# Optimization experiments

Hardware: AMD Instinct MI355X
Metric: run time of the kernel (lower is better)

## Reference

```python
"""Hybrid decoder block: parallel head groups (Hymba-style) of RetNet chunkwise retention and S5 diagonal state-space mixing, then a squared-ReLU MLP, with Gemma-2 sandwich RMSNorm.

Inputs : x (BATCH, SEQ, D_MODEL) float32 plus learned parameters (leading DEPTH axis).
Output : (BATCH, SEQ, D_MODEL).
"""
import math
import jax, jax.numpy as jnp
from jax import lax

D_MODEL = 1024
BATCH = 4
SEQ = 8192
DEPTH = 1

D_MIX = D_MODEL
RET_WIDTH = D_MIX // 2
RET_HEADS = 4
RET_HEAD_DIM = RET_WIDTH // RET_HEADS
RET_CHUNK = 128
ROPE_BASE = 10000.0
SSM_WIDTH = D_MIX - RET_WIDTH
SSM_GROUP = 16
SSM_GROUPS = SSM_WIDTH // SSM_GROUP
SSM_STATE = 64
DT_MIN = 1e-3
DT_MAX = 1e-1
D_FF = 4 * D_MODEL
NORM_EPS = 1e-6
IN_COLS = 4 * RET_WIDTH + SSM_WIDTH


def rmsnorm(x, g):
    xf = x.astype(jnp.float32)
    y = xf * lax.rsqrt(jnp.mean(xf * xf, axis=-1, keepdims=True) + NORM_EPS) * g.astype(jnp.float32)
    return y.astype(x.dtype)


def rope(x):
    L, d = x.shape[1], x.shape[-1]
    half = d // 2
    inv_freq = ROPE_BASE ** (-jnp.arange(half, dtype=jnp.float32) / half)
    ang = jnp.arange(L, dtype=jnp.float32)[:, None] * inv_freq[None, :]
    cos = jnp.cos(ang)[None, :, None, :]
    sin = jnp.sin(ang)[None, :, None, :]
    x1, x2 = x[..., :half], x[..., half:]
    return jnp.concatenate([x1 * cos - x2 * sin, x1 * sin + x2 * cos], axis=-1)


def retention_chunkwise(q, k, v):
    """Multi-scale retention, chunkwise-recurrent form. q,k,v: (B, L, H, d) float32."""
    B, L, H, d = q.shape
    C = RET_CHUNK
    nc = L // C
    log_gamma = jnp.log(1.0 - jnp.exp(jnp.linspace(math.log(1.0 / 32), math.log(1.0 / 512), H))).astype(jnp.float32)
    q = q.reshape(B, nc, C, H, d)
    k = k.reshape(B, nc, C, H, d)
    v = v.reshape(B, nc, C, H, d)
    idx = jnp.arange(C, dtype=jnp.float32)
    diff = idx[:, None] - idx[None, :]
    decay = jnp.where(diff[None] >= 0, jnp.exp(jnp.maximum(diff, 0.0)[None] * log_gamma[:, None, None]), 0.0)
    s = jnp.einsum('bnihk,bnjhk->bnhij', q, k) * decay[None, None]
    inner = jnp.einsum('bnhij,bnjhd->bnihd', s, v)
    zeta = jnp.exp((C - 1 - idx)[None, :] * log_gamma[:, None])
    S = jnp.einsum('bnjhk,bnjhd,hj->bnhkd', k, v, zeta)
    g_chunk = jnp.exp(C * log_gamma)[None, :, None, None]

    def step(R, S_i):
        return g_chunk * R + S_i, R

    R0 = jnp.zeros((B, H, d, d), jnp.float32)
    _, R_prev = lax.scan(step, R0, jnp.moveaxis(S, 1, 0))
    R_prev = jnp.moveaxis(R_prev, 0, 1)
    xi = jnp.exp((idx + 1.0)[None, :] * log_gamma[:, None])
    cross = jnp.einsum('bnihk,bnhkd,hi->bnihd', q, R_prev, xi)
    return (inner + cross).reshape(B, L, H, d)


def head_groupnorm(y, g):
    mu = jnp.mean(y, axis=-1, keepdims=True)
    var = jnp.mean(jnp.square(y - mu), axis=-1, keepdims=True)
    yn = (y - mu) * lax.rsqrt(var + NORM_EPS)
    return yn * g.astype(jnp.float32).reshape(RET_HEADS, RET_HEAD_DIM)


def s5_scan(u, lam_re, lam_im, log_dt, b_re, b_im, c_re, c_im, d_skip):
    """S5 diagonal complex SSM, MIMO per channel group. u: (B, L, SSM_WIDTH) -> (B, L, SSM_WIDTH) float32."""
    B, L, _ = u.shape
    uf = u.astype(jnp.float32).reshape(B, L, SSM_GROUPS, SSM_GROUP)
    lam = lax.complex(jnp.minimum(lam_re.astype(jnp.float32), -1e-4), lam_im.astype(jnp.float32))
    dt = jnp.exp(log_dt.astype(jnp.float32))[:, None]
    lam_bar = jnp.exp(lam * dt)
    b_c = lax.complex(b_re.astype(jnp.float32), b_im.astype(jnp.float32))
    b_bar = ((lam_bar - 1.0) / lam)[:, :, None] * b_c
    bu = jnp.einsum('blgc,gpc->blgp', uf.astype(jnp.complex64), b_bar)
    a = jnp.broadcast_to(lam_bar, bu.shape)

    def combine(e1, e2):
        a1, x1 = e1
        a2, x2 = e2
        return a2 * a1, a2 * x1 + x2

    _, states = lax.associative_scan(combine, (a, bu), axis=1)
    c_c = lax.complex(c_re.astype(jnp.float32), c_im.astype(jnp.float32))
    y = jnp.real(jnp.einsum('blgp,gcp->blgc', states, c_c))
    y = y + d_skip.astype(jnp.float32).reshape(SSM_GROUPS, SSM_GROUP) * uf
    return y.reshape(B, L, SSM_WIDTH)


def setup_inputs(seed: int = 0) -> dict:
    key = jax.random.key(seed)
    ks = jax.random.split(key, 20)
    f32 = jnp.float32
    nrm = lambda k, shape, scale: (jax.random.normal(k, shape, f32) * scale)
    gain = lambda k, shape: 1.0 + 0.02 * jax.random.normal(k, shape, f32)
    x = jax.random.normal(ks[0], (BATCH, SEQ, D_MODEL), f32)
    lam_im_base = math.pi * jnp.arange(SSM_STATE, dtype=f32)
    return {
        "x": x,
        "norm_mix_pre": gain(ks[1], (DEPTH, D_MODEL)),
        "norm_mix_post": gain(ks[2], (DEPTH, D_MODEL)),
        "w_in": nrm(ks[3], (DEPTH, D_MODEL, IN_COLS), D_MODEL ** -0.5),
        "ret_gn_gain": gain(ks[4], (DEPTH, RET_WIDTH)),
        "ssm_lambda_re": -0.5 + 0.01 * jax.random.normal(ks[5], (DEPTH, SSM_GROUPS, SSM_STATE), f32),
        "ssm_lambda_im": lam_im_base + 0.01 * jax.random.normal(ks[6], (DEPTH, SSM_GROUPS, SSM_STATE), f32),
        "ssm_log_dt": jax.random.uniform(ks[7], (DEPTH, SSM_GROUPS), f32, math.log(DT_MIN), math.log(DT_MAX)),
        "ssm_b_re": nrm(ks[8], (DEPTH, SSM_GROUPS, SSM_STATE, SSM_GROUP), (2 * SSM_GROUP) ** -0.5),
        "ssm_b_im": nrm(ks[9], (DEPTH, SSM_GROUPS, SSM_STATE, SSM_GROUP), (2 * SSM_GROUP) ** -0.5),
        "ssm_c_re": nrm(ks[10], (DEPTH, SSM_GROUPS, SSM_GROUP, SSM_STATE), (2 * SSM_STATE) ** -0.5),
        "ssm_c_im": nrm(ks[11], (DEPTH, SSM_GROUPS, SSM_GROUP, SSM_STATE), (2 * SSM_STATE) ** -0.5),
        "ssm_d": nrm(ks[12], (DEPTH, SSM_WIDTH), 1.0),
        "w_glu": nrm(ks[13], (DEPTH, SSM_WIDTH, 2 * SSM_WIDTH), SSM_WIDTH ** -0.5),
        "w_out": nrm(ks[14], (DEPTH, D_MIX, D_MODEL), D_MIX ** -0.5),
        "norm_mlp_pre": gain(ks[15], (DEPTH, D_MODEL)),
        "norm_mlp_post": gain(ks[16], (DEPTH, D_MODEL)),
        "w_ff1": nrm(ks[17], (DEPTH, D_MODEL, D_FF), D_MODEL ** -0.5),
        "w_ff2": nrm(ks[18], (DEPTH, D_FF, D_MODEL), D_FF ** -0.5),
    }


def reference(x, norm_mix_pre, norm_mix_post, w_in, ret_gn_gain, ssm_lambda_re, ssm_lambda_im,
              ssm_log_dt, ssm_b_re, ssm_b_im, ssm_c_re, ssm_c_im, ssm_d, w_glu, w_out,
              norm_mlp_pre, norm_mlp_post, w_ff1, w_ff2):
    B, L, _ = x.shape
    for i in range(DEPTH):
        h = rmsnorm(x, norm_mix_pre[i])
        proj = h @ w_in[i]
        q, k, v, gate, u = jnp.split(proj, [RET_WIDTH, 2 * RET_WIDTH, 3 * RET_WIDTH, 4 * RET_WIDTH], axis=-1)
        heads = lambda t: t.astype(jnp.float32).reshape(B, L, RET_HEADS, RET_HEAD_DIM)
        qh = rope(heads(q))
        kh = rope(heads(k)) * (RET_HEAD_DIM ** -0.5)
        vh = heads(v)
        y_ret = head_groupnorm(retention_chunkwise(qh, kh, vh), ret_gn_gain[i]).reshape(B, L, RET_WIDTH)
        y_ret = (jax.nn.silu(gate.astype(jnp.float32)) * y_ret).astype(x.dtype)

        y_ssm = jax.nn.gelu(s5_scan(u, ssm_lambda_re[i], ssm_lambda_im[i], ssm_log_dt[i], ssm_b_re[i],
                                    ssm_b_im[i], ssm_c_re[i], ssm_c_im[i], ssm_d[i])).astype(x.dtype)
        glu_a, glu_b = jnp.split(y_ssm @ w_glu[i], 2, axis=-1)
        y_ssm = glu_a * jax.nn.sigmoid(glu_b)

        mix = jnp.concatenate([y_ret, y_ssm], axis=-1) @ w_out[i]
        x = x + rmsnorm(mix, norm_mix_post[i])

        h = rmsnorm(x, norm_mlp_pre[i])
        m = jnp.square(jax.nn.relu(h @ w_ff1[i])) @ w_ff2[i]
        x = x + rmsnorm(m, norm_mlp_post[i])
    return x
```

## Files before the change

kernel.hip:

```cpp
#include <hip/hip_runtime.h>
#include <hip/hip_cooperative_groups.h>
#include <cstdio>
namespace cg = cooperative_groups;

#ifndef N_LAUNCH_PER_PHASE
#define N_LAUNCH_PER_PHASE 0
#endif

#ifndef PROBE_P4_PART
#define PROBE_P4_PART 0
#endif
#ifndef PROBE_DUP
#define PROBE_DUP 0
#endif
#define REPS(k) (1 + ((PROBE_DUP >> (k)) & 1))
#define LAS __attribute__((address_space(3)))
typedef unsigned short bf16_t;
typedef short bf16x8 __attribute__((ext_vector_type(8)));
typedef float f32x4 __attribute__((ext_vector_type(4)));
typedef float f32x2 __attribute__((ext_vector_type(2)));
typedef unsigned u32x4 __attribute__((ext_vector_type(4)));
typedef unsigned u32x2 __attribute__((ext_vector_type(2)));

constexpr int T = 32768, SEQ = 8192, DM = 1024, NIN = 2560, DFF = 4096;
constexpr float EPS = 1e-6f;
constexpr int NPHASE = 11;

constexpr size_t MiB = 1u << 20;
constexpr size_t WS_WIN = 1 * MiB, WS_WGLU = 6 * MiB, WS_WOUT = 7 * MiB, WS_WFF1 = 9 * MiB, WS_WFF2 = 17 * MiB;
constexpr size_t WS_ROPE = 25 * MiB, WS_TW = 29 * MiB, WS_W1S = 49 * MiB, WS_SS = 53 * MiB, WS_SS2 = 55 * MiB, WS_HINC = 57 * MiB;
constexpr size_t WS_XN = 80 * MiB;
constexpr size_t WS_QB = 144 * MiB, WS_KB = 176 * MiB, WS_VB = 208 * MiB, WS_GB = 240 * MiB, WS_AU = 272 * MiB;
constexpr size_t WS_SST = 440 * MiB, WS_RTB = 376 * MiB, WS_YSSM = 408 * MiB;
constexpr size_t WS_YMIX = 312 * MiB;
constexpr size_t WS_HID = 144 * MiB;
constexpr size_t WS_MIXB = 400 * MiB;
constexpr size_t WS_MB = 80 * MiB;

constexpr int LDS_BYTES = 147456;
constexpr int TS = 272;
constexpr int TILE_B = 128 * TS;
// ... 359 lines not shown
    for (int i = 0; i < 4; ++i) {
        const int q = tid + 512 * i, row = q >> 4, pc = q & 15; const float z = exp2f((float)(127 - row) * l2g);
        u32x4 w;
        w.x = cvt_pk_bf16(bf_lo(v[i].x) * z, bf_hi(v[i].x) * z); w.y = cvt_pk_bf16(bf_lo(v[i].y) * z, bf_hi(v[i].y) * z);
        w.z = cvt_pk_bf16(bf_lo(v[i].z) * z, bf_hi(v[i].z) * z); w.w = cvt_pk_bf16(bf_lo(v[i].w) * z, bf_hi(v[i].w) * z);
        *(LAS u32x4*)(dst + row * TS + pc * 16) = w;
    }
}
__device__ __forceinline__ void tile_issue(u32x4 (&v)[4], const bf16_t* src, int ld, int tid) {
#pragma unroll
    for (int i = 0; i < 4; ++i) { const int q = tid + 512 * i, row = q >> 4, pc = q & 15; v[i] = *(const u32x4*)(src + (size_t)row * ld + pc * 8); }
}
__device__ __forceinline__ void tile_commit(LAS unsigned char* dst, const u32x4 (&v)[4], int tid) {
#pragma unroll
    for (int i = 0; i < 4; ++i) { const int q = tid + 512 * i, row = q >> 4, pc = q & 15; *(LAS u32x4*)(dst + row * TS + pc * 16) = v[i]; }
}
__device__ __forceinline__ void tile_commit_zeta(LAS unsigned char* dst, const u32x4 (&v)[4], int tid, float l2g) {
#pragma unroll
    for (int i = 0; i < 4; ++i) {
        const int q = tid + 512 * i, row = q >> 4, pc = q & 15; const float z = exp2f((float)(127 - row) * l2g);
        u32x4 w;
        w.x = cvt_pk_bf16(bf_lo(v[i].x) * z, bf_hi(v[i].x) * z); w.y = cvt_pk_bf16(bf_lo(v[i].y) * z, bf_hi(v[i].y) * z);
        w.z = cvt_pk_bf16(bf_lo(v[i].z) * z, bf_hi(v[i].z) * z); w.w = cvt_pk_bf16(bf_lo(v[i].w) * z, bf_hi(v[i].w) * z);
        *(LAS u32x4*)(dst + row * TS + pc * 16) = w;
    }
}
__device__ __forceinline__ float ret_log2_gamma(int h) { const float g = 1.0f - exp2f(-5.0f - (4.0f / 3.0f) * (float)h); return log2f(g); }

__device__ __forceinline__ int dest_row(int mode, int n) {
    if (mode == 1) { if (n < 1024) { const int sect = n >> 9, w = n & 511, h = w >> 7, j = w & 127; return (sect << 9) + (h << 7) + ((j & 63) << 1) + (j >> 6); } return n; }
    if (mode == 2) { const int bj = n >> 9, rem = n & 511, pn = rem >> 7, j = rem & 127; return (pn << 8) + (bj << 7) + j; }
    return n;
}
__device__ __forceinline__ void p0_transpose_item(const float* W, int K, int N, bf16_t* WT, const float* gain, int mode, LAS float* scr, int item, int lane) {
    const int nblk = N / 32, kb = item / nblk, nb = item % nblk, k0 = 64 * kb, n0 = 32 * nb;
    const float cs = (mode == 1 && n0 >= 512 && n0 < 1024) ? 0.08838834764831845f : 1.0f;
#pragma unroll 8
    for (int i = 0; i < 32; ++i) { const int kk = 2 * i + (lane >> 5); const float g = gain ? gain[k0 + kk] * cs : cs; scr[kk * 33 + (lane & 31)] = W[(size_t)(k0 + kk) * N + n0 + (lane & 31)] * g; }
    LDS_WAIT();
    const int c = lane & 7;
#pragma unroll
    for (int j = 0; j < 4; ++j) { const int n = (lane >> 3) + 8 * j; const LAS float* s = scr + (8 * c) * 33 + n;
        u32x4 o; o.x = cvt_pk_bf16(s[0 * 33], s[1 * 33]); o.y = cvt_pk_bf16(s[2 * 33], s[3 * 33]); o.z = cvt_pk_bf16(s[4 * 33], s[5 * 33]); o.w = cvt_pk_bf16(s[6 * 33], s[7 * 33]);
        *(u32x4*)(WT + (size_t)dest_row(mode, n0 + n) * K + k0 + 8 * c) = o; }
    LDS_WAIT();
}
__device__ __forceinline__ void s5_pow(float lre, float lim, float dt, float j, float& pr, float& pi) {
    const float mag = expf(j * (dt * lre)); float s, c; sincosf(j * (dt * lim), &s, &c); pr = mag * c; pi = mag * s;
}
__device__ __forceinline__ void s5_coef(float lre, float lim, float dt, float& cr, float& ci) {
    float br, bi; s5_pow(lre, lim, dt, 1.0f, br, bi); br -= 1.0f;
    const float den = lre * lre + lim * lim; cr = (br * lre + bi * lim) / den; ci = (bi * lre - br * lim) / den;
}

#define XB_TMO      128
#define XB_XCNT(j)  (256  + 64 * (j))
#define XB_XSUB(j)  (1280 + 64 * (j))
#define XB_XGEN(j)  (2304 + 64 * (j))
#define XB_TOP      3328
#define XB_TOPGEN   3392
#define XCD_BAR_WORDS 3456
#define XB_SPIN_CAP (1u << 18)
__device__ __forceinline__ unsigned xb_ld(unsigned* p)              { return __hip_atomic_load(p, __ATOMIC_RELAXED, __HIP_MEMORY_SCOPE_AGENT); }
__device__ __forceinline__ unsigned xb_add(unsigned* p, unsigned v) { return __hip_atomic_fetch_add(p, v, __ATOMIC_RELAXED, __HIP_MEMORY_SCOPE_AGENT); }
__device__ __forceinline__ unsigned xb_xcc_id() { return (unsigned)__builtin_amdgcn_s_getreg((3 << 11) | 20) & 0xFu; }
#define XB_SPIN(cond, bar) do { unsigned _sp = 0; while (cond) { __builtin_amdgcn_s_sleep(1); \
    if ((++_sp & 255u) == 0u) { if (xb_ld(&(bar)[XB_TMO])) break; if (_sp > XB_SPIN_CAP) { atomicAdd(&(bar)[XB_TMO], 1u); break; } } } } while (0)
struct XcdBarrier { unsigned* bar; unsigned x; volatile LAS unsigned* st; };
__device__ __forceinline__ XcdBarrier xcd_barrier_post(unsigned* bar, volatile LAS unsigned* st) {
    XcdBarrier b; b.bar = bar; b.x = xb_xcc_id(); b.st = st;
    if (threadIdx.x == 0) (void)xb_add(&bar[XB_XCNT(b.x)], 1u);
    return b;
}
__device__ __forceinline__ void xcd_barrier_complete(unsigned* bar, unsigned x, unsigned& nloc, unsigned& nx) {
    const unsigned G = gridDim.x * gridDim.y * gridDim.z;
    unsigned sum, cnt, mine, sp = 0u;
    for (;;) {
// ... 35 lines not shown
    __syncthreads();
}

struct Args { const float* in[19]; float* out; unsigned char* ws; int ph_lo, ph_hi; };

__global__ void __launch_bounds__(512, 2) fwd_kernel(Args a) {
    extern __shared__ __attribute__((aligned(16))) unsigned char lds_raw[];
    LAS unsigned char* lds = (LAS unsigned char*)lds_raw;
    const unsigned lds_addr = (unsigned)(size_t)lds_raw;
    cg::grid_group grid = cg::this_grid();
    const int tid = threadIdx.x, lane = tid & 63, wave = __builtin_amdgcn_readfirstlane(tid >> 6);
    const int G = gridDim.x, bx = blockIdx.x;
    const int lo = a.ph_lo, hi = a.ph_hi;
    unsigned char* ws = a.ws;
#define IN(k) (lo <= (k) && (k) < hi)
#define SEAM(k) do { if (lo <= (k) && (k) + 1 < hi) xcd_barrier(xbar); } while (0)
    volatile LAS unsigned* misc = (volatile LAS unsigned*)(lds + (LDS_BYTES - 64));
    if (tid < 16) misc[tid] = 0u;
    __syncthreads();
    const XcdBarrier xbar = xcd_barrier_post((unsigned*)ws, misc);
    if (lo < 0) grid.sync();

    const float* x = a.in[0];
    const float* g_mix_pre = a.in[1]; const float* g_mix_post = a.in[2]; const float* w_in = a.in[3]; const float* gn_gain = a.in[4];
    const float* lam_re = a.in[5]; const float* lam_im = a.in[6]; const float* log_dt = a.in[7];
    const float* b_re = a.in[8]; const float* b_im = a.in[9]; const float* c_re = a.in[10]; const float* c_im = a.in[11]; const float* d_skip = a.in[12];
    const float* w_glu = a.in[13]; const float* w_out = a.in[14]; const float* g_mlp_pre = a.in[15]; const float* g_mlp_post = a.in[16];
    const float* w_ff1 = a.in[17]; const float* w_ff2 = a.in[18];
    float* out = a.out;

    bf16_t* WIN = (bf16_t*)(ws + WS_WIN); bf16_t* WGLU = (bf16_t*)(ws + WS_WGLU); bf16_t* WOUT = (bf16_t*)(ws + WS_WOUT);
    bf16_t* WFF1 = (bf16_t*)(ws + WS_WFF1); bf16_t* WFF2 = (bf16_t*)(ws + WS_WFF2);
    float* ROPE = (float*)(ws + WS_ROPE); bf16_t* TW = (bf16_t*)(ws + WS_TW); bf16_t* W1S = (bf16_t*)(ws + WS_W1S);
    float* SS = (float*)(ws + WS_SS); float* SS2 = (float*)(ws + WS_SS2); float* HINC = (float*)(ws + WS_HINC);
    bf16_t* XN = (bf16_t*)(ws + WS_XN);
    bf16_t* QB = (bf16_t*)(ws + WS_QB); bf16_t* KB = (bf16_t*)(ws + WS_KB); bf16_t* VB = (bf16_t*)(ws + WS_VB); bf16_t* GB = (bf16_t*)(ws + WS_GB);
    bf16_t* AU = (bf16_t*)(ws + WS_AU); bf16_t* SST = (bf16_t*)(ws + WS_SST); bf16_t* RTB = (bf16_t*)(ws + WS_RTB);
    bf16_t* YSSM = (bf16_t*)(ws + WS_YSSM); bf16_t* YMIX = (bf16_t*)(ws + WS_YMIX);
    bf16_t* MIXB = (bf16_t*)(ws + WS_MIXB); bf16_t* HID = (bf16_t*)(ws + WS_HID); bf16_t* MB = (bf16_t*)(ws + WS_MB);

    if (IN(0)) for (int rep = 0; rep < REPS(0); ++rep) {
        const int gw = bx * 8 + wave, NGW = G * 8;
        {
            LAS float* scr = (LAS float*)(lds + wave * 16384);
            constexpr int I_IN = (DM / 64) * (NIN / 32), I_GLU = (512 / 64) * (1024 / 32), I_OUT = (DM / 64) * (DM / 32), I_F1 = (DM / 64) * (DFF / 32), I_F2 = (DFF / 64) * (DM / 32);
            constexpr int NITEMS = I_IN + I_GLU + I_OUT + I_F1 + I_F2;
            for (int it = gw; it < NITEMS; it += NGW) {
                int r = it;
                if (r < I_IN) { p0_transpose_item(w_in, DM, NIN, WIN, g_mix_pre, 1, scr, r, lane); continue; } r -= I_IN;
                if (r < I_GLU) { p0_transpose_item(w_glu, 512, 1024, WGLU, nullptr, 2, scr, r, lane); continue; } r -= I_GLU;
                if (r < I_OUT) { p0_transpose_item(w_out, DM, DM, WOUT, nullptr, 0, scr, r, lane); continue; } r -= I_OUT;
                if (r < I_F1) { p0_transpose_item(w_ff1, DM, DFF, WFF1, g_mlp_pre, 0, scr, r, lane); continue; } r -= I_F1;
                p0_transpose_item(w_ff2, DFF, DM, WFF2, nullptr, 0, scr, r, lane);
            }
        }
        for (int m = gw; m < T; m += NGW) {
            const f32x4* xr = (const f32x4*)(x + (size_t)m * DM) + lane;
            f32x4 v[4]; float s = 0.f;
#pragma unroll
            for (int j = 0; j < 4; ++j) { v[j] = xr[64 * j]; s += (v[j][0] * v[j][0] + v[j][1] * v[j][1]) + (v[j][2] * v[j][2] + v[j][3] * v[j][3]); }
            const float rstd = 1.0f / sqrtf(wave_sum(s) * (1.0f / DM) + EPS);
            u32x2* o8 = (u32x2*)(XN + (size_t)m * DM) + lane;
#pragma unroll
            for (int j = 0; j < 4; ++j) { u32x2 w; w.x = cvt_pk_bf16(v[j][0] * rstd, v[j][1] * rstd); w.y = cvt_pk_bf16(v[j][2] * rstd, v[j][3] * rstd); o8[64 * j] = w; }
        }
        const float rope_inv = (float)pow(10000.0, -(double)(tid & 63) / 64.0);
        for (int i = bx * 512 + tid; i < SEQ * 64; i += G * 512) {
            const int pos = i >> 6;
            const float inv = rope_inv;
            const float ang = (float)pos * inv; float s, c; sincosf(ang, &s, &c);
            *(f32x2*)(ROPE + (size_t)i * 2) = (f32x2){c, s};
        }
        for (int i = bx * 512 + tid; i < 32 * 32 * 64; i += G * 512) {
            {
                const int q = i & 63, t = (i >> 6) & 31, g = i >> 11;
                const float lre = fminf(lam_re[g * 64 + q], -1e-4f), lim = lam_im[g * 64 + q], dt = expf(log_dt[g]);
                float pr, pi; s5_pow(lre, lim, dt, (float)(t + 1), pr, pi);
#pragma unroll 4
                for (int c = 0; c < 16; ++c) {
                    const float cr = c_re[(g * 16 + c) * 64 + q], ci = c_im[(g * 16 + c) * 64 + q];
                    const float zr = cr * pr - ci * pi, zi = cr * pi + ci * pr;
                    bf16_t* row = TW + (size_t)(g * 512 + t * 16 + c) * 640 + 512;
                    row[q] = f2bf(zr); row[64 + q] = f2bf(-zi);
                }
            }
            {
                const int s = i & 31, p = (i >> 5) & 63, g = i >> 11;
                const float lre = fminf(lam_re[g * 64 + p], -1e-4f), lim = lam_im[g * 64 + p], dt = expf(log_dt[g]);
                float pr, pi, cr, ci; s5_pow(lre, lim, dt, (float)(31 - s), pr, pi); s5_coef(lre, lim, dt, cr, ci);
                const float wr_ = pr * cr - pi * ci, wi_ = pr * ci + pi * cr;
                float zr[16], zi[16];
#pragma unroll
                for (int c = 0; c < 16; ++c) { const float br = b_re[(g * 64 + p) * 16 + c], bi = b_im[(g * 64 + p) * 16 + c]; zr[c] = wr_ * br - wi_ * bi; zi[c] = wr_ * bi + wi_ * br; }
                u32x4* o0 = (u32x4*)(W1S + (size_t)(g * 128 + p) * 512 + s * 16);
                u32x4* o1 = (u32x4*)(W1S + (size_t)(g * 128 + 64 + p) * 512 + s * 16);
                u32x4 w;
                w.x = cvt_pk_bf16(zr[0], zr[1]); w.y = cvt_pk_bf16(zr[2], zr[3]); w.z = cvt_pk_bf16(zr[4], zr[5]); w.w = cvt_pk_bf16(zr[6], zr[7]); o0[0] = w;
// ... 113 lines not shown
#pragma unroll
                for (int j = 0; j < 16; ++j) s[j] = sp[(size_t)(n0 + j) * 8192];
#pragma unroll
                for (int j = 0; j < 16; ++j) { rp[(size_t)(n0 + j) * 8192] = cvt_pk_bf16(r0, r1); r0 = gch * r0 + bf_lo(s[j]); r1 = gch * r1 + bf_hi(s[j]); }
            }
        }
        {
            LAS float* X = (LAS float*)lds;
            for (int it = bx; it < 128; it += G) {
                const int b = it >> 5, g = it & 31, p = tid & 63, seg = tid >> 6;
                const float lre = fminf(lam_re[g * 64 + p], -1e-4f), lim = lam_im[g * 64 + p], dt = expf(log_dt[g]);
                float ar, ai, Ar, Ai; s5_pow(lre, lim, dt, 32.0f, ar, ai); s5_pow(lre, lim, dt, 1024.0f, Ar, Ai);
                const float* hp = HINC + ((size_t)(g * 1024 + b * 256 + seg * 32)) * 128 + p;
                float xr = 0.f, xi = 0.f;
                for (int i = 0; i < 32; ++i) { const float hr = hp[(size_t)i * 128], hi_ = hp[(size_t)i * 128 + 64]; const float nr = ar * xr - ai * xi + hr, ni = ar * xi + ai * xr + hi_; xr = nr; xi = ni; }
                X[(seg * 64 + p) * 2] = xr; X[(seg * 64 + p) * 2 + 1] = xi;
                __syncthreads();
                float cr = 0.f, ci = 0.f;
                for (int s = 0; s < seg; ++s) { const float tr = X[(s * 64 + p) * 2], ti = X[(s * 64 + p) * 2 + 1]; const float nr = Ar * cr - Ai * ci + tr, ni = Ar * ci + Ai * cr + ti; cr = nr; ci = ni; }
                bf16_t* op = AU + ((size_t)(g * 1024 + b * 256 + seg * 32)) * 640 + 512 + p;
                xr = cr; xi = ci;
                for (int i = 0; i < 32; ++i) {
                    op[(size_t)i * 640] = f2bf(xr); op[(size_t)i * 640 + 64] = f2bf(xi);
                    const float hr = hp[(size_t)i * 128], hi_ = hp[(size_t)i * 128 + 64]; const float nr = ar * xr - ai * xi + hr, ni = ar * xi + ai * xr + hi_; xr = nr; xi = ni;
                }
                __syncthreads();
            }
        }
    }
    SEAM(3);

    if (IN(4)) for (int rep = 0; rep < REPS(4); ++rep) {
        const bool solo = (hi - lo == 1);
        if (!(solo && PROBE_P4_PART == 2)) {
            pg8::Gemm g{AU, TW, 640, 640, 640, (size_t)1024 * 640, (size_t)512 * 640}; pg8::BatchOrder S{G, bx};
            pg8::EpiSsm E{AU, d_skip, YSSM};
            pg8::gemm_phase(lds, g, S, E);
        }
        const int fr = lane & 15, fq = lane >> 4;
        constexpr int OQ = 0, OK_ = TILE_B, OV = 2 * TILE_B, OR = 3 * TILE_B;
        u32x4 rq[4], rk[4], rv[4], rr[4];
        int it = bx;
#define R3_ISSUE(IT) do { const int n_ = (IT) & 63, h_ = ((IT) >> 6) & 3, b_ = (IT) >> 8; const size_t t0_ = (size_t)b_ * SEQ + n_ * 128; \
            tile_issue(rq, QB + t0_ * 512 + h_ * 128, 512, tid); tile_issue(rk, KB + t0_ * 512 + h_ * 128, 512, tid); \
            tile_issue(rv, VB + t0_ * 512 + h_ * 128, 512, tid); tile_issue(rr, RTB + (size_t)(IT) * 16384, 128, tid); } while (0)
        if (solo && PROBE_P4_PART == 1) it = 1024;
        for (; it < 1024; it += G) {
            const int n = it & 63, h = (it >> 6) & 3, b = it >> 8;
            const float l2g = ret_log2_gamma(h);
            const size_t tok0 = (size_t)b * SEQ + n * 128;
            R3_ISSUE(it);
            tile_commit(lds + OQ, rq, tid); tile_commit(lds + OK_, rk, tid); tile_commit(lds + OV, rv, tid); tile_commit(lds + OR, rr, tid);
            __syncthreads();
            const int i = 16 * wave + fr;
            f32x4 sc[8];
#pragma unroll
            for (int nb = 0; nb < 8; ++nb) sc[nb] = (f32x4){0.f, 0.f, 0.f, 0.f};
            mma128<false, false>(sc, lds, lds_addr, OQ, OK_, 16 * wave, lane);
            __syncthreads();
#pragma unroll
            for (int nb = 0; nb < 8; ++nb) {
                f32x4 pv;
#pragma unroll
                for (int e = 0; e < 4; ++e) { const int j = 16 * nb + 4 * fq + e; pv[e] = (i >= j) ? sc[nb][e] * exp2f((float)(i - j) * l2g) : 0.f; }
                u32x2 w; w.x = cvt_pk_bf16(pv[0], pv[1]); w.y = cvt_pk_bf16(pv[2], pv[3]);
                *(LAS u32x2*)(lds + OK_ + i * TS + (16 * nb + 4 * fq) * 2) = w;
            }
            LDS_WAIT();
            __syncthreads();
            f32x4 a1[8], a2[8];
#pragma unroll
            for (int nb = 0; nb < 8; ++nb) { a1[nb] = (f32x4){0.f, 0.f, 0.f, 0.f}; a2[nb] = (f32x4){0.f, 0.f, 0.f, 0.f}; }
            mma128<false, true>(a1, lds, lds_addr, OK_, OV, 16 * wave, lane);
            mma128<false, false>(a2, lds, lds_addr, OQ, OR, 16 * wave, lane);
            const float xi = exp2f((float)(i + 1) * l2g);
            float s1 = 0.f, s2 = 0.f;
#pragma unroll
            for (int nb = 0; nb < 8; ++nb)
#pragma unroll
                for (int e = 0; e < 4; ++e) { const float o = a1[nb][e] + xi * a2[nb][e]; a1[nb][e] = o; s1 += o; s2 += o * o; }
            s1 += __shfl_xor(s1, 16); s1 += __shfl_xor(s1, 32); s2 += __shfl_xor(s2, 16); s2 += __shfl_xor(s2, 32);
            const float mu = s1 * (1.0f / 128.0f), var = fmaxf(s2 * (1.0f / 128.0f) - mu * mu, 0.f), rs = 1.0f / sqrtf(var + EPS);
            const size_t tok = tok0 + i;
#pragma unroll
            for (int nb = 0; nb < 8; ++nb) {
                const int d = 16 * nb + 4 * fq;
                const u32x2 gw = *(const u32x2*)(GB + tok * 512 + h * 128 + d);
                const f32x4 gg = *(const f32x4*)(gn_gain + h * 128 + d);
                const float g0 = bf_lo(gw.x), g1 = bf_hi(gw.x), g2 = bf_lo(gw.y), g3 = bf_hi(gw.y);
                const float y0 = (a1[nb][0] - mu) * rs * gg[0] * (g0 / (1.0f + __expf(-g0)));
                const float y1 = (a1[nb][1] - mu) * rs * gg[1] * (g1 / (1.0f + __expf(-g1)));
                const float y2 = (a1[nb][2] - mu) * rs * gg[2] * (g2 / (1.0f + __expf(-g2)));
                const float y3 = (a1[nb][3] - mu) * rs * gg[3] * (g3 / (1.0f + __expf(-g3)));
                u32x2 w; w.x = cvt_pk_bf16(y0, y1); w.y = cvt_pk_bf16(y2, y3);
                *(u32x2*)(YMIX + tok * 1024 + h * 128 + d) = w;
            }
            __syncthreads();
        }
    }
#undef R3_ISSUE
    SEAM(4);

    if (IN(5)) for (int rep = 0; rep < REPS(5); ++rep) {
        pg8::Gemm g{YSSM, WGLU, 512, 512, 512, 0, 0}; pg8::StaticOrder S; S.init(T, 1024, G, bx);
        pg8::EpiGlu E{YMIX};
        pg8::gemm_phase(lds, g, S, E);
    }
    SEAM(5);

    if (IN(6)) for (int rep = 0; rep < REPS(6); ++rep) {
        pg8::Gemm g{YMIX, WOUT, DM, DM, DM, 0, 0}; pg8::StaticOrder S; S.init(T, DM, G, bx);
        pg8::EpiSS E{MIXB, SS};
        pg8::gemm_phase(lds, g, S, E);
    }
    SEAM(6);

    if (IN(7)) for (int rep = 0; rep < REPS(7); ++rep) {
        const int gw = bx * 8 + wave, NGW = G * 8;
        for (int m = gw; m < T; m += NGW) {
            const f32x4* sp = (const f32x4*)(SS + (size_t)m * 16);
            const f32x4 p0 = sp[0], p1 = sp[1], p2 = sp[2], p3 = sp[3];
            const float ssum = ((p0[0] + p0[1]) + (p0[2] + p0[3])) + ((p1[0] + p1[1]) + (p1[2] + p1[3])) + ((p2[0] + p2[1]) + (p2[2] + p2[3])) + ((p3[0] + p3[1]) + (p3[2] + p3[3]));
            const float rstd = 1.0f / sqrtf(ssum * (1.0f / DM) + EPS);
            const f32x4* xr = (const f32x4*)(x + (size_t)m * DM) + lane;
            const u32x2* mr = (const u32x2*)(MIXB + (size_t)m * DM) + lane;
            const f32x4* gr = (const f32x4*)g_mix_post + lane;
            f32x4 v[4]; float s = 0.f;
#pragma unroll
            for (int j = 0; j < 4; ++j) {
                const f32x4 xv = xr[64 * j], gv = gr[64 * j]; const u32x2 mw = mr[64 * j];
                v[j][0] = xv[0] + bf_lo(mw.x) * rstd * gv[0]; v[j][1] = xv[1] + bf_hi(mw.x) * rstd * gv[1];
                v[j][2] = xv[2] + bf_lo(mw.y) * rstd * gv[2]; v[j][3] = xv[3] + bf_hi(mw.y) * rstd * gv[3];
                s += (v[j][0] * v[j][0] + v[j][1] * v[j][1]) + (v[j][2] * v[j][2] + v[j][3] * v[j][3]);
            }
            const float rstd1 = 1.0f / sqrtf(wave_sum(s) * (1.0f / DM) + EPS);
            u32x2* o8 = (u32x2*)(XN + (size_t)m * DM) + lane;
#pragma unroll
            for (int j = 0; j < 4; ++j) { u32x2 w; w.x = cvt_pk_bf16(v[j][0] * rstd1, v[j][1] * rstd1); w.y = cvt_pk_bf16(v[j][2] * rstd1, v[j][3] * rstd1); o8[64 * j] = w; }
        }
    }
    SEAM(7);

    if (IN(8)) for (int rep = 0; rep < REPS(8); ++rep) {
        pg8::Gemm g{XN, WFF1, DM, DM, DM, 0, 0}; pg8::StaticOrder S; S.init(T, DFF, G, bx);
        pg8::EpiRelu2 E{HID};
        pg8::gemm_phase(lds, g, S, E);
    }
    SEAM(8);

    if (IN(9)) for (int rep = 0; rep < REPS(9); ++rep) {
        pg8::Gemm g{HID, WFF2, DFF, DFF, DFF, 0, 0}; pg8::StaticOrder S; S.init(T, DM, G, bx);
        pg8::EpiSS E{MB, SS2};
        pg8::gemm_phase(lds, g, S, E);
    }
    SEAM(9);

    if (IN(10)) {
        const int gw = bx * 8 + wave, NGW = G * 8;
        for (int m = gw; m < T; m += NGW) {
            const f32x4 pa = *((const f32x4*)(SS + (size_t)m * 16) + (lane & 3)), pb = *((const f32x4*)(SS2 + (size_t)m * 16) + (lane & 3));
            float sa = (pa[0] + pa[1]) + (pa[2] + pa[3]), sb = (pb[0] + pb[1]) + (pb[2] + pb[3]);
            sa += __shfl_xor(sa, 1); sa += __shfl_xor(sa, 2); sb += __shfl_xor(sb, 1); sb += __shfl_xor(sb, 2);
            const float rstd1 = 1.0f / sqrtf(sa * (1.0f / DM) + EPS), rstd2 = 1.0f / sqrtf(sb * (1.0f / DM) + EPS);
            const f32x4* xr = (const f32x4*)(x + (size_t)m * DM) + lane;
            const u32x2* ar = (const u32x2*)(MIXB + (size_t)m * DM) + lane;
            const u32x2* mr = (const u32x2*)(MB + (size_t)m * DM) + lane;
            const f32x4* g1r = (const f32x4*)g_mix_post + lane; const f32x4* g2r = (const f32x4*)g_mlp_post + lane;
            f32x4* orow = (f32x4*)(out + (size_t)m * DM) + lane;
#pragma unroll
            for (int j = 0; j < 4; ++j) {
                f32x4 xv = xr[64 * j]; const f32x4 ga = g1r[64 * j], gb = g2r[64 * j]; const u32x2 aw = ar[64 * j], mw = mr[64 * j];
                xv[0] = (xv[0] + bf_lo(aw.x) * rstd1 * ga[0]) + bf_lo(mw.x) * rstd2 * gb[0]; xv[1] = (xv[1] + bf_hi(aw.x) * rstd1 * ga[1]) + bf_hi(mw.x) * rstd2 * gb[1];
                xv[2] = (xv[2] + bf_lo(aw.y) * rstd1 * ga[2]) + bf_lo(mw.y) * rstd2 * gb[2]; xv[3] = (xv[3] + bf_hi(aw.y) * rstd1 * ga[3]) + bf_hi(mw.y) * rstd2 * gb[3];
                orow[64 * j] = xv;
            }
        }
    }
#undef IN
#undef SEAM
}

extern "C" void kernel_launch(void* const* d_in, const int* in_sizes, int n_in, void* d_out, int out_size, void* d_ws, size_t ws_size, hipStream_t stream) {
    static int grid = 0;
    if (grid == 0) {
        int dev = 0, cus = 0, per_cu = 0;
        hipGetDevice(&dev);
        hipDeviceGetAttribute(&cus, hipDeviceAttributeMultiprocessorCount, dev);
        hipFuncSetAttribute((const void*)fwd_kernel, hipFuncAttributeMaxDynamicSharedMemorySize, LDS_BYTES);
        if (hipOccupancyMaxActiveBlocksPerMultiprocessor(&per_cu, (const void*)fwd_kernel, 512, LDS_BYTES) != hipSuccess || per_cu < 1) per_cu = 1;
        (void)hipGetLastError();
        grid = cus * per_cu;
        if (grid <= 0) grid = 256;
    }
    Args a{};
    for (int i = 0; i < 19; ++i) a.in[i] = (const float*)d_in[i];
    a.out = (float*)d_out; a.ws = (unsigned char*)d_ws;
#if N_LAUNCH_PER_PHASE
    for (int ph = 0; ph < NPHASE; ++ph) {
        a.ph_lo = ph; a.ph_hi = ph + 1;
        void* args[] = {&a};
        hipError_t e = hipLaunchCooperativeKernel((const void*)fwd_kernel, dim3(grid), dim3(512), args, LDS_BYTES, stream);
        if (e != hipSuccess) { fprintf(stderr, "cooperative launch (phase %d) failed: %s (grid %d)\n", ph, hipGetErrorString(e), grid); break; }
    }
#else
    a.ph_lo = 0; a.ph_hi = NPHASE;
    (void)hipMemsetAsync(d_ws, 0, 16384, stream);
    void* args[] = {&a};
// ... 12 lines not shown
```

Before: 1.130 ms.

## Software-pipeline weight transpose and two-row batching in row-wise norm phases

The weight transpose phase is double-buffered in registers, so the next item's global loads are issued before the current item is written through LDS. The elementwise RMSNorm phases (0, 7, 10) now handle two rows per wave per iteration to keep more loads in flight, and hoist the gain vectors out of the row loop. Phase 7 no longer rereads fp32 x: it rebuilds x from the bf16 normalized row times a saved per-row RMS scale (stored in a new scratch buffer at a fixed workspace offset). That halves the x read traffic but adds bf16 rounding error to the residual. A PROBE_P4_DUP timing knob is also added, off by default.

```diff
diff --git a/kernel.hip b/kernel.hip
--- a/kernel.hip
+++ b/kernel.hip
@@ -7,6 +7,9 @@
 #define N_LAUNCH_PER_PHASE 0
 #endif
 
+#ifndef PROBE_P4_DUP
+#define PROBE_P4_DUP 0
+#endif
 #ifndef PROBE_P4_PART
 #define PROBE_P4_PART 0
 #endif
@@ -432,17 +435,23 @@
     if (mode == 2) { const int bj = n >> 9, rem = n & 511, pn = rem >> 7, j = rem & 127; return (pn << 8) + (bj << 7) + j; }
     return n;
 }
-__device__ __forceinline__ void p0_transpose_item(const float* W, int K, int N, bf16_t* WT, const float* gain, int mode, LAS float* scr, int item, int lane) {
-    const int nblk = N / 32, kb = item / nblk, nb = item % nblk, k0 = 64 * kb, n0 = 32 * nb;
-    const float cs = (mode == 1 && n0 >= 512 && n0 < 1024) ? 0.08838834764831845f : 1.0f;
-#pragma unroll 8
-    for (int i = 0; i < 32; ++i) { const int kk = 2 * i + (lane >> 5); const float g = gain ? gain[k0 + kk] * cs : cs; scr[kk * 33 + (lane & 31)] = W[(size_t)(k0 + kk) * N + n0 + (lane & 31)] * g; }
+struct TrItem { const float* W; bf16_t* WT; const float* gain; int K, N, mode, item; };
+__device__ __forceinline__ void p0_tr_load(const TrItem& t, float (&v)[32], int lane) {
+    const int nblk = t.N / 32, kb = t.item / nblk, nb = t.item % nblk, k0 = 64 * kb, n0 = 32 * nb;
+    const float cs = (t.mode == 1 && n0 >= 512 && n0 < 1024) ? 0.08838834764831845f : 1.0f;
+#pragma unroll
+    for (int i = 0; i < 32; ++i) { const int kk = 2 * i + (lane >> 5); const float g = t.gain ? t.gain[k0 + kk] * cs : cs; v[i] = t.W[(size_t)(k0 + kk) * t.N + n0 + (lane & 31)] * g; }
+}
+__device__ __forceinline__ void p0_tr_finish(const TrItem& t, const float (&v)[32], LAS float* scr, int lane) {
+    const int nblk = t.N / 32, kb = t.item / nblk, nb = t.item % nblk, k0 = 64 * kb, n0 = 32 * nb;
+#pragma unroll
+    for (int i = 0; i < 32; ++i) { const int kk = 2 * i + (lane >> 5); scr[kk * 33 + (lane & 31)] = v[i]; }
     LDS_WAIT();
     const int c = lane & 7;
 #pragma unroll
     for (int j = 0; j < 4; ++j) { const int n = (lane >> 3) + 8 * j; const LAS float* s = scr + (8 * c) * 33 + n;
         u32x4 o; o.x = cvt_pk_bf16(s[0 * 33], s[1 * 33]); o.y = cvt_pk_bf16(s[2 * 33], s[3 * 33]); o.z = cvt_pk_bf16(s[4 * 33], s[5 * 33]); o.w = cvt_pk_bf16(s[6 * 33], s[7 * 33]);
-        *(u32x4*)(WT + (size_t)dest_row(mode, n0 + n) * K + k0 + 8 * c) = o; }
+        *(u32x4*)(t.WT + (size_t)dest_row(t.mode, n0 + n) * t.K + k0 + 8 * c) = o; }
     LDS_WAIT();
 }
 __device__ __forceinline__ void s5_pow(float lre, float lim, float dt, float j, float& pr, float& pi) {
@@ -544,6 +553,7 @@
     bf16_t* WIN = (bf16_t*)(ws + WS_WIN); bf16_t* WGLU = (bf16_t*)(ws + WS_WGLU); bf16_t* WOUT = (bf16_t*)(ws + WS_WOUT);
     bf16_t* WFF1 = (bf16_t*)(ws + WS_WFF1); bf16_t* WFF2 = (bf16_t*)(ws + WS_WFF2);
     float* ROPE = (float*)(ws + WS_ROPE); bf16_t* TW = (bf16_t*)(ws + WS_TW); bf16_t* W1S = (bf16_t*)(ws + WS_W1S);
+    float* XSC = (float*)(ws + 73 * MiB);
     float* SS = (float*)(ws + WS_SS); float* SS2 = (float*)(ws + WS_SS2); float* HINC = (float*)(ws + WS_HINC);
     bf16_t* XN = (bf16_t*)(ws + WS_XN);
     bf16_t* QB = (bf16_t*)(ws + WS_QB); bf16_t* KB = (bf16_t*)(ws + WS_KB); bf16_t* VB = (bf16_t*)(ws + WS_VB); bf16_t* GB = (bf16_t*)(ws + WS_GB);
@@ -557,24 +567,51 @@
             LAS float* scr = (LAS float*)(lds + wave * 16384);
             constexpr int I_IN = (DM / 64) * (NIN / 32), I_GLU = (512 / 64) * (1024 / 32), I_OUT = (DM / 64) * (DM / 32), I_F1 = (DM / 64) * (DFF / 32), I_F2 = (DFF / 64) * (DM / 32);
             constexpr int NITEMS = I_IN + I_GLU + I_OUT + I_F1 + I_F2;
-            for (int it = gw; it < NITEMS; it += NGW) {
-                int r = it;
-                if (r < I_IN) { p0_transpose_item(w_in, DM, NIN, WIN, g_mix_pre, 1, scr, r, lane); continue; } r -= I_IN;
-                if (r < I_GLU) { p0_transpose_item(w_glu, 512, 1024, WGLU, nullptr, 2, scr, r, lane); continue; } r -= I_GLU;
-                if (r < I_OUT) { p0_transpose_item(w_out, DM, DM, WOUT, nullptr, 0, scr, r, lane); continue; } r -= I_OUT;
-                if (r < I_F1) { p0_transpose_item(w_ff1, DM, DFF, WFF1, g_mlp_pre, 0, scr, r, lane); continue; } r -= I_F1;
-                p0_transpose_item(w_ff2, DFF, DM, WFF2, nullptr, 0, scr, r, lane);
-            }
-        }
-        for (int m = gw; m < T; m += NGW) {
-            const f32x4* xr = (const f32x4*)(x + (size_t)m * DM) + lane;
-            f32x4 v[4]; float s = 0.f;
-#pragma unroll
-            for (int j = 0; j < 4; ++j) { v[j] = xr[64 * j]; s += (v[j][0] * v[j][0] + v[j][1] * v[j][1]) + (v[j][2] * v[j][2] + v[j][3] * v[j][3]); }
-            const float rstd = 1.0f / sqrtf(wave_sum(s) * (1.0f / DM) + EPS);
-            u32x2* o8 = (u32x2*)(XN + (size_t)m * DM) + lane;
-#pragma unroll
-            for (int j = 0; j < 4; ++j) { u32x2 w; w.x = cvt_pk_bf16(v[j][0] * rstd, v[j][1] * rstd); w.y = cvt_pk_bf16(v[j][2] * rstd, v[j][3] * rstd); o8[64 * j] = w; }
+#define TR_DECODE(IT, t) do { int r_ = (IT); \
+                if (r_ < I_IN) { t = TrItem{w_in, WIN, g_mix_pre, DM, NIN, 1, r_}; break; } r_ -= I_IN; \
+                if (r_ < I_GLU) { t = TrItem{w_glu, WGLU, nullptr, 512, 1024, 2, r_}; break; } r_ -= I_GLU; \
+                if (r_ < I_OUT) { t = TrItem{w_out, WOUT, nullptr, DM, DM, 0, r_}; break; } r_ -= I_OUT; \
+                if (r_ < I_F1) { t = TrItem{w_ff1, WFF1, g_mlp_pre, DM, DFF, 0, r_}; break; } r_ -= I_F1; \
+                t = TrItem{w_ff2, WFF2, nullptr, DFF, DM, 0, r_}; } while (0)
+            int it = gw;
+            TrItem cur, nxt; float va[32], vb[32];
+            if (it < NITEMS) { TR_DECODE(it, cur); p0_tr_load(cur, va, lane); }
+            while (it < NITEMS) {
+                const int itn = it + NGW;
+                if (itn < NITEMS) { TR_DECODE(itn, nxt); p0_tr_load(nxt, vb, lane); }
+                p0_tr_finish(cur, va, scr, lane);
+                it = itn;
+                if (it >= NITEMS) break;
+                const int itn2 = it + NGW;
+                if (itn2 < NITEMS) { TR_DECODE(itn2, cur); p0_tr_load(cur, va, lane); }
+                p0_tr_finish(nxt, vb, scr, lane);
+                it = itn2;
+            }
+#undef TR_DECODE
+        }
+        for (int m = gw; m < T; m += 2 * NGW) {
+            const int m2 = m + NGW;
+            const bool has2 = m2 < T;
+            const f32x4* xr0 = (const f32x4*)(x + (size_t)m * DM) + lane;
+            const f32x4* xr1 = (const f32x4*)(x + (size_t)(has2 ? m2 : m) * DM) + lane;
+            f32x4 v0[4], v1[4]; float s0 = 0.f, s1 = 0.f;
+#pragma unroll
+            for (int j = 0; j < 4; ++j) { v0[j] = xr0[64 * j]; v1[j] = xr1[64 * j]; }
+#pragma unroll
+            for (int j = 0; j < 4; ++j) {
+                s0 += (v0[j][0] * v0[j][0] + v0[j][1] * v0[j][1]) + (v0[j][2] * v0[j][2] + v0[j][3] * v0[j][3]);
+                s1 += (v1[j][0] * v1[j][0] + v1[j][1] * v1[j][1]) + (v1[j][2] * v1[j][2] + v1[j][3] * v1[j][3]);
+            }
+            const float q0 = sqrtf(wave_sum(s0) * (1.0f / DM) + EPS), q1 = sqrtf(wave_sum(s1) * (1.0f / DM) + EPS);
+            const float r0 = 1.0f / q0, r1 = 1.0f / q1;
+            if (lane == 0) { XSC[m] = q0; if (has2) XSC[m2] = q1; }
+            u32x2* o0 = (u32x2*)(XN + (size_t)m * DM) + lane; u32x2* o1 = (u32x2*)(XN + (size_t)m2 * DM) + lane;
+#pragma unroll
+            for (int j = 0; j < 4; ++j) { u32x2 w; w.x = cvt_pk_bf16(v0[j][0] * r0, v0[j][1] * r0); w.y = cvt_pk_bf16(v0[j][2] * r0, v0[j][3] * r0); o0[64 * j] = w; }
+            if (has2) {
+#pragma unroll
+                for (int j = 0; j < 4; ++j) { u32x2 w; w.x = cvt_pk_bf16(v1[j][0] * r1, v1[j][1] * r1); w.y = cvt_pk_bf16(v1[j][2] * r1, v1[j][3] * r1); o1[64 * j] = w; }
+            }
         }
         const float rope_inv = (float)pow(10000.0, -(double)(tid & 63) / 64.0);
         for (int i = bx * 512 + tid; i < SEQ * 64; i += G * 512) {
@@ -754,13 +791,14 @@
 
     if (IN(4)) for (int rep = 0; rep < REPS(4); ++rep) {
         const bool solo = (hi - lo == 1);
-        if (!(solo && PROBE_P4_PART == 2)) {
+        if (!(solo && PROBE_P4_PART == 2)) for (int rep4 = 0; rep4 < (PROBE_P4_DUP == 1 ? 2 : 1); ++rep4) {
             pg8::Gemm g{AU, TW, 640, 640, 640, (size_t)1024 * 640, (size_t)512 * 640}; pg8::BatchOrder S{G, bx};
             pg8::EpiSsm E{AU, d_skip, YSSM};
             pg8::gemm_phase(lds, g, S, E);
         }
         const int fr = lane & 15, fq = lane >> 4;
         constexpr int OQ = 0, OK_ = TILE_B, OV = 2 * TILE_B, OR = 3 * TILE_B;
+        for (int rep4 = 0; rep4 < (PROBE_P4_DUP == 2 ? 2 : 1); ++rep4) {
         u32x4 rq[4], rk[4], rv[4], rr[4];
         int it = bx;
 #define R3_ISSUE(IT) do { const int n_ = (IT) & 63, h_ = ((IT) >> 6) & 3, b_ = (IT) >> 8; const size_t t0_ = (size_t)b_ * SEQ + n_ * 128; \
@@ -819,6 +857,7 @@
             }
             __syncthreads();
         }
+        }
     }
 #undef R3_ISSUE
     SEAM(4);
@@ -839,26 +878,41 @@
 
     if (IN(7)) for (int rep = 0; rep < REPS(7); ++rep) {
         const int gw = bx * 8 + wave, NGW = G * 8;
-        for (int m = gw; m < T; m += NGW) {
-            const f32x4* sp = (const f32x4*)(SS + (size_t)m * 16);
-            const f32x4 p0 = sp[0], p1 = sp[1], p2 = sp[2], p3 = sp[3];
-            const float ssum = ((p0[0] + p0[1]) + (p0[2] + p0[3])) + ((p1[0] + p1[1]) + (p1[2] + p1[3])) + ((p2[0] + p2[1]) + (p2[2] + p2[3])) + ((p3[0] + p3[1]) + (p3[2] + p3[3]));
-            const float rstd = 1.0f / sqrtf(ssum * (1.0f / DM) + EPS);
-            const f32x4* xr = (const f32x4*)(x + (size_t)m * DM) + lane;
-            const u32x2* mr = (const u32x2*)(MIXB + (size_t)m * DM) + lane;
-            const f32x4* gr = (const f32x4*)g_mix_post + lane;
-            f32x4 v[4]; float s = 0.f;
-#pragma unroll
-            for (int j = 0; j < 4; ++j) {
-                const f32x4 xv = xr[64 * j], gv = gr[64 * j]; const u32x2 mw = mr[64 * j];
-                v[j][0] = xv[0] + bf_lo(mw.x) * rstd * gv[0]; v[j][1] = xv[1] + bf_hi(mw.x) * rstd * gv[1];
-                v[j][2] = xv[2] + bf_lo(mw.y) * rstd * gv[2]; v[j][3] = xv[3] + bf_hi(mw.y) * rstd * gv[3];
-                s += (v[j][0] * v[j][0] + v[j][1] * v[j][1]) + (v[j][2] * v[j][2] + v[j][3] * v[j][3]);
-            }
-            const float rstd1 = 1.0f / sqrtf(wave_sum(s) * (1.0f / DM) + EPS);
-            u32x2* o8 = (u32x2*)(XN + (size_t)m * DM) + lane;
-#pragma unroll
-            for (int j = 0; j < 4; ++j) { u32x2 w; w.x = cvt_pk_bf16(v[j][0] * rstd1, v[j][1] * rstd1); w.y = cvt_pk_bf16(v[j][2] * rstd1, v[j][3] * rstd1); o8[64 * j] = w; }
+        const f32x4* gr = (const f32x4*)g_mix_post + lane;
+        f32x4 gv[4];
+#pragma unroll
+        for (int j = 0; j < 4; ++j) gv[j] = gr[64 * j];
+        for (int m0 = gw; m0 < T; m0 += 2 * NGW) {
+            f32x4 xv[2][4]; u32x2 mw[2][4]; float rs[2];
+#pragma unroll
+            for (int r = 0; r < 2; ++r) {
+                const int m = (m0 + r * NGW < T) ? m0 + r * NGW : m0;
+                const f32x4 pa = *((const f32x4*)(SS + (size_t)m * 16) + (lane & 3));
+                float sa = (pa[0] + pa[1]) + (pa[2] + pa[3]); sa += __shfl_xor(sa, 1); sa += __shfl_xor(sa, 2);
+                rs[r] = 1.0f / sqrtf(sa * (1.0f / DM) + EPS);
+                const u32x2* xr = (const u32x2*)(XN + (size_t)m * DM) + lane; const u32x2* mr = (const u32x2*)(MIXB + (size_t)m * DM) + lane;
+                const float xs = XSC[m];
+#pragma unroll
+                for (int j = 0; j < 4; ++j) { const u32x2 xw = xr[64 * j]; xv[r][j] = (f32x4){bf_lo(xw.x) * xs, bf_hi(xw.x) * xs, bf_lo(xw.y) * xs, bf_hi(xw.y) * xs}; mw[r][j] = mr[64 * j]; }
+            }
+#pragma unroll
+            for (int r = 0; r < 2; ++r) {
+                const int m = m0 + r * NGW;
+                if (m < T) {
+                    float sq = 0.f;
+#pragma unroll
+                    for (int j = 0; j < 4; ++j) {
+                        f32x4& v = xv[r][j];
+                        v[0] += bf_lo(mw[r][j].x) * rs[r] * gv[j][0]; v[1] += bf_hi(mw[r][j].x) * rs[r] * gv[j][1];
+                        v[2] += bf_lo(mw[r][j].y) * rs[r] * gv[j][2]; v[3] += bf_hi(mw[r][j].y) * rs[r] * gv[j][3];
+                        sq += (v[0] * v[0] + v[1] * v[1]) + (v[2] * v[2] + v[3] * v[3]);
+                    }
+                    const float rstd1 = 1.0f / sqrtf(wave_sum(sq) * (1.0f / DM) + EPS);
+                    u32x2* o8 = (u32x2*)(XN + (size_t)m * DM) + lane;
+#pragma unroll
+                    for (int j = 0; j < 4; ++j) { const f32x4 v = xv[r][j]; u32x2 w; w.x = cvt_pk_bf16(v[0] * rstd1, v[1] * rstd1); w.y = cvt_pk_bf16(v[2] * rstd1, v[3] * rstd1); o8[64 * j] = w; }
+                }
+            }
         }
     }
     SEAM(7);
@@ -879,22 +933,37 @@
 
     if (IN(10)) {
         const int gw = bx * 8 + wave, NGW = G * 8;
-        for (int m = gw; m < T; m += NGW) {
-            const f32x4 pa = *((const f32x4*)(SS + (size_t)m * 16) + (lane & 3)), pb = *((const f32x4*)(SS2 + (size_t)m * 16) + (lane & 3));
-            float sa = (pa[0] + pa[1]) + (pa[2] + pa[3]), sb = (pb[0] + pb[1]) + (pb[2] + pb[3]);
-            sa += __shfl_xor(sa, 1); sa += __shfl_xor(sa, 2); sb += __shfl_xor(sb, 1); sb += __shfl_xor(sb, 2);
-            const float rstd1 = 1.0f / sqrtf(sa * (1.0f / DM) + EPS), rstd2 = 1.0f / sqrtf(sb * (1.0f / DM) + EPS);
-            const f32x4* xr = (const f32x4*)(x + (size_t)m * DM) + lane;
-            const u32x2* ar = (const u32x2*)(MIXB + (size_t)m * DM) + lane;
-            const u32x2* mr = (const u32x2*)(MB + (size_t)m * DM) + lane;
-            const f32x4* g1r = (const f32x4*)g_mix_post + lane; const f32x4* g2r = (const f32x4*)g_mlp_post + lane;
-            f32x4* orow = (f32x4*)(out + (size_t)m * DM) + lane;
-#pragma unroll
-            for (int j = 0; j < 4; ++j) {
-                f32x4 xv = xr[64 * j]; const f32x4 ga = g1r[64 * j], gb = g2r[64 * j]; const u32x2 aw = ar[64 * j], mw = mr[64 * j];
-                xv[0] = (xv[0] + bf_lo(aw.x) * rstd1 * ga[0]) + bf_lo(mw.x) * rstd2 * gb[0]; xv[1] = (xv[1] + bf_hi(aw.x) * rstd1 * ga[1]) + bf_hi(mw.x) * rstd2 * gb[1];
-                xv[2] = (xv[2] + bf_lo(aw.y) * rstd1 * ga[2]) + bf_lo(mw.y) * rstd2 * gb[2]; xv[3] = (xv[3] + bf_hi(aw.y) * rstd1 * ga[3]) + bf_hi(mw.y) * rstd2 * gb[3];
-                orow[64 * j] = xv;
+        const f32x4* g1r = (const f32x4*)g_mix_post + lane; const f32x4* g2r = (const f32x4*)g_mlp_post + lane;
+        f32x4 ga[4], gb[4];
+#pragma unroll
+        for (int j = 0; j < 4; ++j) { ga[j] = g1r[64 * j]; gb[j] = g2r[64 * j]; }
+        for (int m0 = gw; m0 < T; m0 += 2 * NGW) {
+            f32x4 xv[2][4]; u32x2 aw[2][4], mw[2][4]; float r1[2], r2[2];
+#pragma unroll
+            for (int r = 0; r < 2; ++r) {
+                const int m = (m0 + r * NGW < T) ? m0 + r * NGW : m0;
+                const f32x4 pa = *((const f32x4*)(SS + (size_t)m * 16) + (lane & 3)), pb = *((const f32x4*)(SS2 + (size_t)m * 16) + (lane & 3));
+                float sa = (pa[0] + pa[1]) + (pa[2] + pa[3]), sb = (pb[0] + pb[1]) + (pb[2] + pb[3]);
+                sa += __shfl_xor(sa, 1); sa += __shfl_xor(sa, 2); sb += __shfl_xor(sb, 1); sb += __shfl_xor(sb, 2);
+                r1[r] = 1.0f / sqrtf(sa * (1.0f / DM) + EPS); r2[r] = 1.0f / sqrtf(sb * (1.0f / DM) + EPS);
+                const f32x4* xr = (const f32x4*)(x + (size_t)m * DM) + lane;
+                const u32x2* ar = (const u32x2*)(MIXB + (size_t)m * DM) + lane; const u32x2* mr = (const u32x2*)(MB + (size_t)m * DM) + lane;
+#pragma unroll
+                for (int j = 0; j < 4; ++j) { xv[r][j] = xr[64 * j]; aw[r][j] = ar[64 * j]; mw[r][j] = mr[64 * j]; }
+            }
+#pragma unroll
+            for (int r = 0; r < 2; ++r) {
+                const int m = m0 + r * NGW;
+                if (m < T) {
+                    f32x4* orow = (f32x4*)(out + (size_t)m * DM) + lane;
+#pragma unroll
+                    for (int j = 0; j < 4; ++j) {
+                        f32x4 v = xv[r][j];
+                        v[0] = (v[0] + bf_lo(aw[r][j].x) * r1[r] * ga[j][0]) + bf_lo(mw[r][j].x) * r2[r] * gb[j][0]; v[1] = (v[1] + bf_hi(aw[r][j].x) * r1[r] * ga[j][1]) + bf_hi(mw[r][j].x) * r2[r] * gb[j][1];
+                        v[2] = (v[2] + bf_lo(aw[r][j].y) * r1[r] * ga[j][2]) + bf_lo(mw[r][j].y) * r2[r] * gb[j][2]; v[3] = (v[3] + bf_hi(aw[r][j].y) * r1[r] * ga[j][3]) + bf_hi(mw[r][j].y) * r2[r] * gb[j][3];
+                        orow[64 * j] = v;
+                    }
+                }
             }
         }
     }
```

Result: no change. 1.113 ms (-1.5%).
